# Optimization experiments

Hardware: AMD Instinct MI355X
Metric: run time of the kernel (lower is better)

The kernel has to match this reference:

```python
import math
import jax, jax.numpy as jnp
from jax import lax


D_MODEL = 1024
BATCH = 8
SEQ = 2048
DEPTH = 4

N_A_LAYERS = DEPTH // 2
N_B_LAYERS = DEPTH - N_A_LAYERS
POOL_WINDOWS = (2, 4, 8, 16)
N_POOL_GROUPS = len(POOL_WINDOWS)
POOL_GROUP = D_MODEL // N_POOL_GROUPS
HEAD_DIM = 64
N_HEADS = D_MODEL // HEAD_DIM
MOBA_BLOCK = 256
MOBA_TOPK = 3
Q_BLOCK = 128
NUM_BUCKETS = 32
MAX_DISTANCE = 128
D_FF = -(-8 * D_MODEL // (3 * 256)) * 256
EPS = 1e-6


def rmsnorm(x, g):
    xf = x.astype(jnp.float32)
    y = xf * lax.rsqrt(jnp.mean(xf * xf, axis=-1, keepdims=True) + EPS)
    return (y * g.astype(jnp.float32)).astype(x.dtype)


def pool_mixer(h, w, scale):
    B, T, D = h.shape
    hf = h.astype(jnp.float32)
    csum = jnp.concatenate([jnp.zeros((B, 1, D), jnp.float32), jnp.cumsum(hf, axis=1)], axis=1)
    t = jnp.arange(T)
    outs = []
    for g, win in enumerate(POOL_WINDOWS):
        sl = slice(g * POOL_GROUP, (g + 1) * POOL_GROUP)
        start = jnp.maximum(t + 1 - win, 0)
        cnt = (t + 1 - start).astype(jnp.float32)
        window_sum = csum[:, 1:, sl] - jnp.take(csum[:, :, sl], start, axis=1)
        outs.append(window_sum / cnt[None, :, None] - hf[:, :, sl])
    d = jnp.stack(outs, axis=2).astype(h.dtype)
    y = jnp.einsum('btgc,gce->btge', d, w).reshape(B, T, D)
    return y * scale


def swiglu(h, w_gate_up, w_down):
    gu = h @ w_gate_up
    gate, up = jnp.split(gu, 2, axis=-1)
    return (jax.nn.silu(gate) * up) @ w_down


def rel_bucket(n):
    max_exact = NUM_BUCKETS // 2
    nf = jnp.maximum(n, max_exact).astype(jnp.float32)
    large = max_exact + (jnp.log(nf / max_exact) / math.log(MAX_DISTANCE / max_exact)
                         * (NUM_BUCKETS - max_exact)).astype(jnp.int32)
    large = jnp.minimum(large, NUM_BUCKETS - 1)
    return jnp.where(n < max_exact, n, large)


def shared_kv(x, g, w_kv):
    B, T, D = x.shape
    h = rmsnorm(x, g)
    kv = h @ w_kv
    k, v = jnp.split(kv, 2, axis=-1)
    n_blocks = -(-T // MOBA_BLOCK)
    pad = n_blocks * MOBA_BLOCK - T

    def to_blocks(a):
        a = a.reshape(B, T, N_HEADS, HEAD_DIM).transpose(0, 2, 1, 3)
        a = jnp.pad(a, ((0, 0), (0, 0), (0, pad), (0, 0)))
        return a.reshape(B, N_HEADS, n_blocks, MOBA_BLOCK, HEAD_DIM)

    k_blocks = to_blocks(k)
    v_blocks = to_blocks(v)
    k_mean = jnp.mean(k_blocks.astype(jnp.float32), axis=3).astype(k_blocks.dtype)
    return k_blocks, v_blocks, k_mean


def moba_attention(q, k_blocks, v_blocks, k_mean, rel_bias):
    B, T = q.shape[0], q.shape[1]
    n_q = T // Q_BLOCK
    n_blocks = k_blocks.shape[2]
    topk = min(MOBA_TOPK, n_blocks)
    scale = HEAD_DIM ** -0.5
    h_idx = jnp.arange(N_HEADS)[:, None, None]
    bias_t = rel_bias.T.astype(jnp.float32)
    q_blocks = q.transpose(0, 2, 1, 3).reshape(B, N_HEADS, n_q, Q_BLOCK, HEAD_DIM)
    q_blocks = q_blocks.transpose(0, 2, 1, 3, 4).reshape(B * n_q, N_HEADS, Q_BLOCK, HEAD_DIM)
    b_idx = jnp.repeat(jnp.arange(B), n_q)
    qb_idx = jnp.tile(jnp.arange(n_q), B)
    j_blk = jnp.arange(MOBA_BLOCK)

    def step(args):
        qblk, b, qb = args
        kb = k_blocks[b]
        vb = v_blocks[b]
        km = k_mean[b]
        qs = qb * Q_BLOCK
        own = qs // MOBA_BLOCK
        qpos = qs + jnp.arange(Q_BLOCK)
        gate = jnp.einsum('hqd,hnd->hqn', qblk, km).astype(jnp.float32)
        gate = jnp.where(jnp.arange(n_blocks)[None, None, :] < own, gate, -jnp.inf)
        _, sel = lax.top_k(gate, topk)
        sel_valid = jnp.arange(topk) < jnp.minimum(own, topk)
        k_sel = kb[h_idx, sel]
        v_sel = vb[h_idx, sel]
        s_sel = jnp.einsum('hqd,hqkjd->hqkj', qblk, k_sel).astype(jnp.float32) * scale
        kpos_sel = sel[..., None] * MOBA_BLOCK + j_blk
        k_own = lax.dynamic_index_in_dim(kb, own, axis=1, keepdims=False)
        v_own = lax.dynamic_index_in_dim(vb, own, axis=1, keepdims=False)
        s_own = jnp.einsum('hqd,hjd->hqj', qblk, k_own).astype(jnp.float32) * scale
        kpos_own = own * MOBA_BLOCK + j_blk
        L_sel = topk * MOBA_BLOCK
        s = jnp.concatenate([s_sel.reshape(N_HEADS, Q_BLOCK, L_sel), s_own], axis=-1)
        kpos = jnp.concatenate([kpos_sel.reshape(N_HEADS, Q_BLOCK, L_sel),
                                jnp.broadcast_to(kpos_own[None, None, :], (N_HEADS, Q_BLOCK, MOBA_BLOCK))], axis=-1)
        valid_sel = jnp.broadcast_to(sel_valid[None, None, :, None], (N_HEADS, Q_BLOCK, topk, MOBA_BLOCK)).reshape(N_HEADS, Q_BLOCK, L_sel)
        valid_own = jnp.broadcast_to(kpos_own[None, None, :] <= qpos[None, :, None], (N_HEADS, Q_BLOCK, MOBA_BLOCK))
        valid = jnp.concatenate([valid_sel, valid_own], axis=-1)
        bucket = rel_bucket(jnp.maximum(qpos[None, :, None] - kpos, 0))
        bias = bias_t[h_idx, bucket]
        s = jnp.where(valid, s + bias, -jnp.inf)
        p = jax.nn.softmax(s, axis=-1).astype(vb.dtype)
        p_sel = p[..., :L_sel].reshape(N_HEADS, Q_BLOCK, topk, MOBA_BLOCK)
        p_own = p[..., L_sel:]
        return (jnp.einsum('hqkj,hqkjd->hqd', p_sel, v_sel)
                + jnp.einsum('hqj,hjd->hqd', p_own, v_own))

    o = lax.map(step, (q_blocks, b_idx, qb_idx))
    o = o.reshape(B, n_q, N_HEADS, Q_BLOCK, HEAD_DIM).transpose(0, 1, 3, 2, 4)
    return o.reshape(B, T, D_MODEL)


def setup_inputs(seed: int = 0) -> dict:
    key = jax.random.key(seed)
    ks = jax.random.split(key, 14)
    f32 = jnp.float32
    nrm = lambda k, shape: jax.random.normal(k, shape, f32)
    x = nrm(ks[0], (BATCH, SEQ, D_MODEL))
    norm_mixer = 1.0 + 0.05 * nrm(ks[1], (DEPTH, D_MODEL))
    norm_ffn = 1.0 + 0.05 * nrm(ks[2], (DEPTH, D_MODEL))
    pool_w = nrm(ks[3], (N_A_LAYERS, N_POOL_GROUPS, POOL_GROUP, POOL_GROUP)) * POOL_GROUP ** -0.5
    pool_scale = 1.0 + 0.05 * nrm(ks[4], (N_A_LAYERS, D_MODEL))
    kv_norm = 1.0 + 0.05 * nrm(ks[5], (D_MODEL,))
    w_kv = nrm(ks[6], (D_MODEL, 2 * D_MODEL)) * D_MODEL ** -0.5
    w_q = nrm(ks[7], (N_B_LAYERS, D_MODEL, D_MODEL)) * D_MODEL ** -0.5
    w_o = nrm(ks[8], (N_B_LAYERS, D_MODEL, D_MODEL)) * D_MODEL ** -0.5
    rel_bias = 0.5 * nrm(ks[9], (NUM_BUCKETS, N_HEADS))
    w_gate_up = nrm(ks[10], (DEPTH, D_MODEL, 2 * D_FF)) * D_MODEL ** -0.5
    w_down = nrm(ks[11], (DEPTH, D_FF, D_MODEL)) * D_FF ** -0.5
    final_norm = 1.0 + 0.05 * nrm(ks[12], (D_MODEL,))
    return {'x': x, 'norm_mixer': norm_mixer, 'norm_ffn': norm_ffn, 'pool_w': pool_w,
            'pool_scale': pool_scale, 'kv_norm': kv_norm, 'w_kv': w_kv, 'w_q': w_q, 'w_o': w_o,
            'rel_bias': rel_bias, 'w_gate_up': w_gate_up, 'w_down': w_down, 'final_norm': final_norm}


def reference(x, norm_mixer, norm_ffn, pool_w, pool_scale, kv_norm, w_kv, w_q, w_o,
              rel_bias, w_gate_up, w_down, final_norm):
    B, T, D = x.shape
    k_blocks = v_blocks = k_mean = None
    for layer in range(DEPTH):
        if layer < N_A_LAYERS:
            x = x + pool_mixer(rmsnorm(x, norm_mixer[layer]), pool_w[layer], pool_scale[layer])
        else:
            j = layer - N_A_LAYERS
            if j == 0:
                k_blocks, v_blocks, k_mean = shared_kv(x, kv_norm, w_kv)
            h = rmsnorm(x, norm_mixer[layer])
            q = (h @ w_q[j]).reshape(B, T, N_HEADS, HEAD_DIM)
            o = moba_attention(q, k_blocks, v_blocks, k_mean, rel_bias)
            x = x + o @ w_o[j]
        x = x + swiglu(rmsnorm(x, norm_ffn[layer]), w_gate_up[layer], w_down[layer])
    return rmsnorm(x, final_norm)
```

## Files before the change

kernel.hip:

```cpp
#include <hip/hip_runtime.h>
#include <cstdio>
#include <cstdint>

#define LAS __attribute__((address_space(3)))
typedef unsigned short bf16_t;
typedef short bf16x8 __attribute__((ext_vector_type(8)));
typedef float f32x4 __attribute__((ext_vector_type(4)));
typedef unsigned u32x4 __attribute__((ext_vector_type(4)));
typedef unsigned u32x2 __attribute__((ext_vector_type(2)));
typedef float f32x2_t __attribute__((ext_vector_type(2)));
typedef __bf16 bf16x2_t __attribute__((ext_vector_type(2)));

constexpr int BATCH = 8, SEQ = 2048, D = 1024, M = BATCH * SEQ, DFF = 2816, NGU = 2 * DFF, NH = 16, HD = 64, NBLK = SEQ / 256;
constexpr float EPS = 1e-6f;
constexpr float QSCALE = 0.125f * 1.4426950408889634f;
constexpr float LOG2E = 1.4426950408889634f;

constexpr size_t MiB = 1u << 20;
constexpr size_t WS_CTL = 0;
constexpr size_t WS_KMP = 1 * MiB;
constexpr size_t WS_SS = 2 * MiB;
constexpr size_t WS_BIAS = 3 * MiB;
constexpr size_t WS_WPOOL = 4 * MiB;
constexpr size_t WS_WKVQ = 5 * MiB;
// ... 99 lines not shown
    const u32x2* xr = (const u32x2*)(XB + (size_t)row * D) + lane; f32x4* orow = (f32x4*)(out + (size_t)row * D) + lane; const f32x4* gr = (const f32x4*)g + lane;
#pragma unroll
    for (int j = 0; j < 4; ++j) { const u32x2 w = xr[64 * j]; const f32x4 gg = gr[64 * j]; const f32x4 v = (f32x4){bf_lo(w.x), bf_hi(w.x), bf_lo(w.y), bf_hi(w.y)}; orow[64 * j] = v * r * gg; }
}

struct Epi {
    const float* base; float* XF; bf16_t* XB; float* SS; bf16_t* ACT; bf16_t* Kb; bf16_t* Vb; bf16_t* Qb; float* KMP;
};
__device__ __forceinline__ float silu_mul(float g, float u) { return g * __builtin_amdgcn_rcpf(1.0f + __builtin_amdgcn_exp2f(g * -LOG2E)) * u; }

namespace pg8 {
#define PG8_LAS __attribute__((address_space(3)))
constexpr int BM = 256, BK = 64, HALF = 128, HTB = HALF * BK * 2  , STAGE_BYTES = 8 * HTB, NXCD = 8, WGM = 8;

#ifndef PG8_OLD_IMAGE
__host__ __device__ __forceinline__ int lds_byte(int r, int c) { return (r >> 3) * 1024 + (r & 7) * 128 + (((c >> 3) ^ ((r >> 1) & 7)) << 4) + (c & 7) * 2; }
__host__ __device__ __forceinline__ void stage_rc(int b, int& R, int& C) { const int st = b >> 10, sb = b & 1023, row = sb >> 7, chs = (sb >> 4) & 7; R = st * 8 + row; C = ((chs ^ ((R >> 1) & 7)) << 3) + ((sb & 15) >> 1); }
#else
__host__ __device__ __forceinline__ int lds_byte(int r, int c) { const int st = (r >> 4) * 2 + (c >> 5), rr = r & 15, cc = c & 31, ob = rr * 64 + cc * 2; return st * 1024 + (ob ^ (((ob >> 9) & 1) << 5)); }
__host__ __device__ __forceinline__ void stage_rc(int b, int& R, int& C) { const int st = b / 1024, sb = b % 1024, swz = sb ^ (((sb >> 9) & 1) << 5); R = (st >> 1) * 16 + swz / 64; C = (st & 1) * 32 + (swz % 64) / 2; }
#endif
__host__ __device__ __forceinline__ int perm32(int rho) { const int n = rho >> 4, i = rho & 15; return 8 * (i >> 2) + 4 * n + (i & 3); }

struct Unit { int pm, pn, hm; };
struct Gemm { const bf16_t* A; const bf16_t* Bt; int lda; int K; int N; int a_pn_cols; };

struct StaticOrder {
    int nM, nN, nwg, G, c;
    __device__ void init(int M_, int N_, int G_, int c_) { nM = M_ / BM; nN = N_ / BM; nwg = nM * nN; G = G_; c = c_; }
    __device__ bool next(int i, Unit& u) const {
        const long L = (long)i * G + c; if (L >= nwg) return false;
        int wgid = (int)L; { const int q = nwg / NXCD, r = nwg % NXCD, xcd = wgid % NXCD, off = wgid / NXCD; wgid = (xcd < r ? xcd * (q + 1) : r * (q + 1) + (xcd - r) * q) + off; }
        const int nig = WGM * nN, gid = wgid / nig, fm = gid * WGM, gsz = (nM - fm) < WGM ? (nM - fm) : WGM;
        u.pm = fm + ((wgid % nig) % gsz); u.pn = (wgid % nig) / gsz; u.hm = -1; return true;
    }
};
struct TailHalfOrder : StaticOrder {
    __device__ bool next(int i, Unit& u) const {
        const int full = nwg / G;
        if (i < full || 2 * (nwg % G) != G) return StaticOrder::next(i, u);
        if (i > full) return false;
        const int xcd = c % NXCD, k = c / NXCD, off = full * (G / NXCD) + (k >> 1);
        const int q = nwg / NXCD; int wgid = xcd * q + off;
        const int nig = WGM * nN, gid = wgid / nig, fm = gid * WGM, gsz = (nM - fm) < WGM ? (nM - fm) : WGM;
        u.pm = fm + ((wgid % nig) % gsz); u.pn = (wgid % nig) / gsz; u.hm = k & 1; return true;
    }
};

struct EpiResid {
    static constexpr bool PERM = true;
    static constexpr bool ACC_INIT = true;
    const bf16_t* XB; bf16_t* XBo; float* SS;
    float* fout; const float* gfin; float* slots; unsigned* cnt; int tid;
    __device__ __forceinline__ void operator()(const f32x4 (&acc)[2][2][4][2], const Unit& u, int wr, int wc, int fr, int fq) const {
        if (fout) { final_fused(acc, u, wr, wc, fr, fq); return; }
#pragma unroll
        for (int ai = 0; ai < 2; ++ai) rows(acc[ai], u, ai, wr, wc, fr, fq);
    }
    __device__ __forceinline__ void final_fused(const f32x4 (&acc)[2][2][4][2], const Unit& u, int wr, int wc, int fr, int fq) const {
        const int col0 = u.pn * BM + wc * 32 + 8 * fq;
        PG8_LAS float* P = (PG8_LAS float*)(131072 + 8192);
        PG8_LAS float* R = (PG8_LAS float*)(131072 + 8192 + 4096);
#pragma unroll
        for (int ai = 0; ai < 2; ++ai)
#pragma unroll
            for (int m = 0; m < 4; ++m) { const int rl = ai * HALF + wr * 64 + m * 16 + fr; const size_t off = (size_t)(u.pm * BM + rl) * D + col0; float ssq = 0.f;
#pragma unroll
                for (int bj = 0; bj < 2; ++bj) { const f32x4 a0 = acc[ai][bj][m][0], a1 = acc[ai][bj][m][1];
                    const float v0 = a0.x, v1 = a0.y, v2 = a0.z, v3 = a0.w, v4 = a1.x, v5 = a1.y, v6 = a1.z, v7 = a1.w;
                    ssq += ((v0 * v0 + v1 * v1) + (v2 * v2 + v3 * v3)) + ((v4 * v4 + v5 * v5) + (v6 * v6 + v7 * v7)); }
                ssq = xor32_sum(xor16_sum(ssq));
                if (fq == 0) P[rl * 4 + wc] = ssq; }
        asm volatile("s_waitcnt lgkmcnt(0)" ::: "memory"); __builtin_amdgcn_s_barrier(); asm volatile("" ::: "memory");
        if (tid < 256) { const float s = (P[tid * 4] + P[tid * 4 + 1]) + (P[tid * 4 + 2] + P[tid * 4 + 3]);
            __hip_atomic_store(slots + (size_t)(u.pm * BM + tid) * 4 + u.pn, s, __ATOMIC_RELAXED, __HIP_MEMORY_SCOPE_AGENT); }
        asm volatile("s_waitcnt vmcnt(0)" ::: "memory"); __builtin_amdgcn_s_barrier(); asm volatile("" ::: "memory");
        if (tid == 0) __hip_atomic_fetch_add(cnt + 64 * u.pm, 1u, __ATOMIC_RELAXED, __HIP_MEMORY_SCOPE_AGENT);
        if (tid < 64) { unsigned spins = 0;
            while ((unsigned)__builtin_amdgcn_readfirstlane((int)__hip_atomic_load(cnt + 64 * u.pm, __ATOMIC_RELAXED, __HIP_MEMORY_SCOPE_AGENT)) < 4u) { __builtin_amdgcn_s_sleep(2); if (++spins > (1u << 22)) break; } }
        asm volatile("s_waitcnt vmcnt(0) lgkmcnt(0)" ::: "memory"); __builtin_amdgcn_s_barrier(); asm volatile("" ::: "memory");
        if (tid < 256) { const float* sl = slots + (size_t)(u.pm * BM + tid) * 4; float s = 0.f;
#pragma unroll
            for (int t = 0; t < 4; ++t) s += __hip_atomic_load(sl + t, __ATOMIC_RELAXED, __HIP_MEMORY_SCOPE_AGENT);
            R[tid] = 1.0f / sqrtf(s * (1.0f / D) + EPS); }
        asm volatile("s_waitcnt vmcnt(0) lgkmcnt(0)" ::: "memory"); __builtin_amdgcn_s_barrier(); asm volatile("" ::: "memory");
        f32x4 g4[2][2];
#pragma unroll
        for (int bj = 0; bj < 2; ++bj) { g4[bj][0] = *(const f32x4*)(gfin + col0 + bj * HALF); g4[bj][1] = *(const f32x4*)(gfin + col0 + bj * HALF + 4); }
#pragma unroll
        for (int ai = 0; ai < 2; ++ai)
#pragma unroll
            for (int m = 0; m < 4; ++m) { const int rl = ai * HALF + wr * 64 + m * 16 + fr; const size_t off = (size_t)(u.pm * BM + rl) * D + col0; const float rs = R[rl];
#pragma unroll
                for (int bj = 0; bj < 2; ++bj) { const f32x4 o0 = acc[ai][bj][m][0] * rs, o1 = acc[ai][bj][m][1] * rs;
                    __builtin_nontemporal_store(o0 * g4[bj][0], (f32x4*)(fout + off + bj * HALF)); __builtin_nontemporal_store(o1 * g4[bj][1], (f32x4*)(fout + off + bj * HALF + 4)); } }
    }
    __device__ __forceinline__ void load_q(u32x4 (&xr)[4], const Unit& u, int ai, int bj, int wr, int wc, int fr, int fq) const {
        const int col0 = u.pn * BM + wc * 32 + 8 * fq + bj * HALF;
#pragma unroll
        for (int m = 0; m < 4; ++m) xr[m] = *(const u32x4*)(XB + (size_t)(u.pm * BM + ai * HALF + wr * 64 + m * 16 + fr) * D + col0);
    }
    static __device__ __forceinline__ void cvt_q(f32x4 (&a)[4][2], const u32x4 (&xr)[4]) {
#pragma unroll
        for (int m = 0; m < 4; ++m) { const u32x4 b = xr[m]; a[m][0] = (f32x4){bf_lo(b.x), bf_hi(b.x), bf_lo(b.y), bf_hi(b.y)}; a[m][1] = (f32x4){bf_lo(b.z), bf_hi(b.z), bf_lo(b.w), bf_hi(b.w)}; }
    }
    __device__ __forceinline__ void rows(const f32x4 (&a)[2][4][2], const Unit& u, int ai, int wr, int wc, int fr, int fq) const {
        const int col0 = u.pn * BM + wc * 32 + 8 * fq;
#pragma unroll
        for (int m = 0; m < 4; ++m) { const int row = u.pm * BM + ai * HALF + wr * 64 + m * 16 + fr; const size_t off = (size_t)row * D + col0; float ssq = 0.f;
#pragma unroll
            for (int bj = 0; bj < 2; ++bj) {
                const f32x4 a0 = a[bj][m][0], a1 = a[bj][m][1];
                u32x4 w; w.x = cvtpk(a0.x, a0.y); w.y = cvtpk(a0.z, a0.w); w.z = cvtpk(a1.x, a1.y); w.w = cvtpk(a1.z, a1.w);
                *(u32x4*)(XBo + off + bj * HALF) = w;
                const float r0 = bf_lo(w.x), r1 = bf_hi(w.x), r2 = bf_lo(w.y), r3 = bf_hi(w.y), r4 = bf_lo(w.z), r5 = bf_hi(w.z), r6 = bf_lo(w.w), r7 = bf_hi(w.w);
                ssq += ((r0 * r0 + r1 * r1) + (r2 * r2 + r3 * r3)) + ((r4 * r4 + r5 * r5) + (r6 * r6 + r7 * r7)); }
            ssq = xor32_sum(xor16_sum(ssq));
            if (fq == 0) SS[(size_t)row * 16 + u.pn * 4 + wc] = ssq; }
    }
};
constexpr int RSTD_TAB_OFF = 131072 + 4096, RSTD_TAG_OFF = RSTD_TAB_OFF + 1024;
__device__ __forceinline__ const PG8_LAS float* rstd_table(const float* SS, int pm, int tid) {
    PG8_LAS float* tab = (PG8_LAS float*)(RSTD_TAB_OFF); volatile PG8_LAS int* tag = (volatile PG8_LAS int*)(RSTD_TAG_OFF);
    if (*tag == pm) return tab;
    if (tid < 256) tab[tid] = row_rstd(SS, pm * BM + tid);
    asm volatile("s_waitcnt lgkmcnt(0)" ::: "memory"); __builtin_amdgcn_s_barrier(); asm volatile("" ::: "memory");
    if (tid == 0) *tag = pm;
    return tab;
}
__device__ __forceinline__ void rstd_table_reset(int tid) { if (tid == 0) *(volatile PG8_LAS int*)(RSTD_TAG_OFF) = -1; }
struct EpiSwiglu {
    static constexpr bool PERM = true; static constexpr bool ACC_INIT = false;
    bf16_t* ACT; const float* SS; int tid; int skip;
    __device__ __forceinline__ void operator()(const f32x4 (&acc)[2][2][4][2], const Unit& u, int wr, int wc, int fr, int fq) const {
        if (skip && SS[0] != 123456.75f) return;
        const int col0 = u.pn * HALF + wc * 32 + 8 * fq;
        const PG8_LAS float* tab = rstd_table(SS, u.pm, tid);
        const int nai = u.hm < 0 ? 2 : 1, rb = u.hm < 0 ? 0 : u.hm * HALF;
#pragma unroll
        for (int ai = 0; ai < 2; ++ai) if (ai < nai)
#pragma unroll
            for (int m = 0; m < 4; ++m) { const int rl = rb + ai * HALF + wr * 64 + m * 16 + fr, row = u.pm * BM + rl; const float rs = tab[rl];
                const f32x4 g0 = acc[ai][0][m][0] * rs, g1 = acc[ai][0][m][1] * rs, u0 = acc[ai][1][m][0] * rs, u1 = acc[ai][1][m][1] * rs;
                const f32x4 x0 = g0 * -LOG2E, x1 = g1 * -LOG2E;
                f32x4 e0, e1; e0.x = __builtin_amdgcn_exp2f(x0.x); e0.y = __builtin_amdgcn_exp2f(x0.y); e0.z = __builtin_amdgcn_exp2f(x0.z); e0.w = __builtin_amdgcn_exp2f(x0.w);
                e1.x = __builtin_amdgcn_exp2f(x1.x); e1.y = __builtin_amdgcn_exp2f(x1.y); e1.z = __builtin_amdgcn_exp2f(x1.z); e1.w = __builtin_amdgcn_exp2f(x1.w);
                const f32x4 d0 = e0 + 1.0f, d1 = e1 + 1.0f;
                f32x4 r0, r1; r0.x = __builtin_amdgcn_rcpf(d0.x); r0.y = __builtin_amdgcn_rcpf(d0.y); r0.z = __builtin_amdgcn_rcpf(d0.z); r0.w = __builtin_amdgcn_rcpf(d0.w);
                r1.x = __builtin_amdgcn_rcpf(d1.x); r1.y = __builtin_amdgcn_rcpf(d1.y); r1.z = __builtin_amdgcn_rcpf(d1.z); r1.w = __builtin_amdgcn_rcpf(d1.w);
                const f32x4 o0 = (g0 * u0) * r0, o1 = (g1 * u1) * r1;
                u32x4 w; w.x = cvtpk(o0.x, o0.y); w.y = cvtpk(o0.z, o0.w); w.z = cvtpk(o1.x, o1.y); w.w = cvtpk(o1.z, o1.w);
                st16_wt(ACT + (size_t)row * DFF + col0, w); }
    }
};
struct EpiKVQ {
    static constexpr bool PERM = true; static constexpr bool ACC_INIT = false;
    bf16_t* Kb; bf16_t* Qb; float* KMP; const float* SS; int pn_off; int tid;
    __device__ __forceinline__ void operator()(const f32x4 (&acc)[2][2][4][2], const Unit& u, int wr, int wc, int fr, int fq) const {
        const int tile = u.pn + pn_off, t = tile >> 2, col0 = (tile & 3) * BM + wc * 32 + 8 * fq;
        const PG8_LAS float* tab = rstd_table(SS, u.pm, tid);
        bf16_t* dst = (t == 2) ? Qb : Kb + (size_t)t * ((size_t)M * D);
#pragma unroll
        for (int ai = 0; ai < 2; ++ai) {
            f32x4 cs[2][2];
#pragma unroll
            for (int bj = 0; bj < 2; ++bj)
#pragma unroll
                for (int n = 0; n < 2; ++n) cs[bj][n] = (f32x4){0.f, 0.f, 0.f, 0.f};
#pragma unroll
            for (int m = 0; m < 4; ++m) { const int rl = ai * HALF + wr * 64 + m * 16 + fr, row = u.pm * BM + rl; const float rs = tab[rl];
#pragma unroll
                for (int bj = 0; bj < 2; ++bj) { const f32x4 v0 = acc[ai][bj][m][0] * rs, v1 = acc[ai][bj][m][1] * rs; cs[bj][0] = cs[bj][0] + v0; cs[bj][1] = cs[bj][1] + v1;
                    u32x4 w; w.x = cvtpk(v0.x, v0.y); w.y = cvtpk(v0.z, v0.w); w.z = cvtpk(v1.x, v1.y); w.w = cvtpk(v1.z, v1.w);
                    *(u32x4*)(dst + (size_t)row * D + col0 + bj * HALF) = w; } }
            if (t == 0) {
#pragma unroll
                for (int bj = 0; bj < 2; ++bj)
#pragma unroll
                    for (int n = 0; n < 2; ++n) { f32x4 c = cs[bj][n];
                        c.x = row16_sum(c.x); c.y = row16_sum(c.y); c.z = row16_sum(c.z); c.w = row16_sum(c.w);
                        if (fr == 0) *(f32x4*)(KMP + ((size_t)u.pm * 4 + 2 * ai + wr) * D + col0 + bj * HALF + 4 * n) = c; }
            }
        }
// ... 8 lines not shown
#pragma unroll
    for (int i = 0; i < 2; ++i) { int R, C; stage_rc(tid * 16 + i * 8192, R, C); const int Rb = Epi::PERM ? ((R & ~31) + perm32(R & 31)) : R;
        voffA[i] = (unsigned)(R * lda + C) * 2u; voffB[i] = (unsigned)(Rb * K + C) * 2u; }
    const size_t kstep = (size_t)(BK * 2);
    const size_t hstepA = (size_t)HALF * lda * 2, hstepB = (size_t)HALF * K * 2;
    const size_t tstepA = 2 * hstepA, tstepB = 2 * hstepB;
    const size_t pnA = (size_t)g.a_pn_cols * 2;
    const unsigned ldsw = (unsigned)wid * 1024u;
    const int aoff[2] = {lds_byte(wr * 64 + fr, fq * 8), lds_byte(wr * 64 + fr, fq * 8 + 32)}, boff[2] = {lds_byte(wc * 32 + fr, fq * 8), lds_byte(wc * 32 + fr, fq * 8 + 32)};
#define PG8_SA(b, h) (((b) * 2 + (h)) * HTB)
#define PG8_SB(b, h) ((4 + (b) * 2 + (h)) * HTB)
#define PG8_STAGE(bufoff, gbase, voff) do { _Pragma("unroll") for (int _i = 0; _i < 2; ++_i) \
        __builtin_amdgcn_global_load_lds((const unsigned*)((const char*)(gbase) + (voff)[_i]), (PG8_LAS unsigned*)(lds + (bufoff) + ldsw + _i * 8192), 16, 0, 0); } while (0)
#define PG8_LDA(dst, b, h) do { _Pragma("unroll") for (int m = 0; m < 4; ++m) _Pragma("unroll") for (int k = 0; k < 2; ++k) dst[m][k] = *(const PG8_LAS bf16x8*)(lds + PG8_SA(b, h) + aoff[k] + m * 2048); } while (0)
#define PG8_LDB(dst, b, h) do { _Pragma("unroll") for (int n = 0; n < 2; ++n) _Pragma("unroll") for (int k = 0; k < 2; ++k) dst[n][k] = *(const PG8_LAS bf16x8*)(lds + PG8_SB(b, h) + boff[k] + n * 2048); } while (0)
#define PG8_MMA(ai, bj, At, Bt) do { __builtin_amdgcn_s_setprio(1); _Pragma("unroll") for (int m = 0; m < 4; ++m) _Pragma("unroll") for (int n = 0; n < 2; ++n) _Pragma("unroll") for (int k = 0; k < 2; ++k) \
        acc[ai][bj][m][n] = __builtin_amdgcn_mfma_f32_16x16x32_bf16(Bt[n][k], At[m][k], acc[ai][bj][m][n], 0, 0, 0); __builtin_amdgcn_s_setprio(0); } while (0)
#define PG8_WAIT_V(n) asm volatile("s_waitcnt vmcnt(" #n ")" ::: "memory")
#define PG8_WAIT_L(n) asm volatile("s_waitcnt lgkmcnt(" #n ")" ::: "memory")
#define PG8_BAR __builtin_amdgcn_s_barrier()
#define PG8_SCHED __builtin_amdgcn_sched_barrier(0)
    Unit cur, nxt; int ui = 0;
    if (!S.next(0, cur)) return;
    f32x4 acc[2][2][4][2];
    u32x4 xr[2][2][4];
    if constexpr (Epi::ACC_INIT) {
#pragma unroll
        for (int a = 0; a < 2; ++a)
#pragma unroll
            for (int b = 0; b < 2; ++b) E.load_q(xr[a][b], cur, a, b, wr, wc, fr, fq);
        PG8_SCHED;
    } else {
#pragma unroll
    for (int a = 0; a < 2; ++a)
#pragma unroll
        for (int b = 0; b < 2; ++b)
#pragma unroll
            for (int m = 0; m < 4; ++m)
#pragma unroll
                for (int n = 0; n < 2; ++n) acc[a][b][m][n] = (f32x4){0.f, 0.f, 0.f, 0.f};
    }
    bf16x8 At[4][2], B0[2][2], B1[2][2];
    const char* cA = (const char*)g.A + (size_t)cur.pm * tstepA + (size_t)cur.pn * pnA + (cur.hm > 0 ? hstepA : 0); const char* cB = (const char*)g.Bt + (size_t)cur.pn * tstepB;
    size_t chs = cur.hm < 0 ? hstepA : 0;
    PG8_STAGE(PG8_SB(0, 0), cB, voffB); PG8_STAGE(PG8_SB(0, 1), cB + hstepB, voffB); PG8_STAGE(PG8_SA(0, 0), cA, voffA); PG8_STAGE(PG8_SA(0, 1), cA + chs, voffA);
    if (wr == 1) PG8_BAR;
    PG8_WAIT_V(2); PG8_BAR;
    PG8_STAGE(PG8_SB(1, 0), cB + kstep, voffB); PG8_STAGE(PG8_SA(1, 0), cA + kstep, voffA); PG8_STAGE(PG8_SB(1, 1), cB + hstepB + kstep, voffB);
    PG8_WAIT_V(6); PG8_BAR;
    if constexpr (Epi::ACC_INIT) {
#pragma unroll
        for (int a = 0; a < 2; ++a)
#pragma unroll
            for (int b = 0; b < 2; ++b) Epi::cvt_q(acc[a][b], xr[a][b]);
        PG8_SCHED;
    }
    for (;;) {
        const bool has_next = S.next(ui + 1, nxt);
        const char* nA = has_next ? (const char*)g.A + (size_t)nxt.pm * tstepA + (size_t)nxt.pn * pnA + (nxt.hm > 0 ? hstepA : 0) : cA; const char* nB = has_next ? (const char*)g.Bt + (size_t)nxt.pn * tstepB : cB;
        const size_t nhs = has_next ? (nxt.hm < 0 ? hstepA : 0) : chs; const bool fullu = cur.hm < 0;
        for (int t = 0; t < nt; t += 2) {
            const bool last = (t == nt - 2);
            const char* a1 = cA + (size_t)(t + 1) * kstep;
            const char* a2 = last ? nA : cA + (size_t)(t + 2) * kstep; const char* b2 = last ? nB : cB + (size_t)(t + 2) * kstep;
            const char* a3 = a2 + kstep; const char* b3 = b2 + kstep;
            PG8_LDB(B0, 0, 0); PG8_LDB(B1, 0, 1); PG8_SCHED; PG8_LDA(At, 0, 0); PG8_STAGE(PG8_SA(1, 1), a1 + chs, voffA);
            PG8_WAIT_V(8); PG8_WAIT_L(0); PG8_BAR; PG8_MMA(0, 0, At, B0); PG8_MMA(0, 1, At, B1); PG8_BAR; PG8_SCHED;
            PG8_LDA(At, 0, 1); PG8_STAGE(PG8_SB(0, 0), b2, voffB); PG8_STAGE(PG8_SB(0, 1), b2 + hstepB, voffB); PG8_STAGE(PG8_SA(0, 0), a2, voffA);
            PG8_WAIT_V(8); PG8_WAIT_L(0); PG8_BAR; if (fullu) { PG8_MMA(1, 0, At, B0); PG8_MMA(1, 1, At, B1); } PG8_BAR; PG8_SCHED;
            PG8_LDB(B0, 1, 0); PG8_LDB(B1, 1, 1); PG8_SCHED; PG8_LDA(At, 1, 0); PG8_STAGE(PG8_SA(0, 1), a2 + (last ? nhs : chs), voffA);
            PG8_WAIT_V(8); PG8_WAIT_L(0); PG8_BAR; PG8_MMA(0, 0, At, B0); PG8_MMA(0, 1, At, B1); PG8_BAR; PG8_SCHED;
            PG8_LDA(At, 1, 1); PG8_STAGE(PG8_SB(1, 0), b3, voffB); PG8_STAGE(PG8_SB(1, 1), b3 + hstepB, voffB); PG8_STAGE(PG8_SA(1, 0), a3, voffA);
            PG8_WAIT_V(8); PG8_WAIT_L(0); PG8_BAR; if (fullu) { PG8_MMA(1, 0, At, B0); PG8_MMA(1, 1, At, B1); } PG8_BAR; PG8_SCHED;
        }
        if (wr == 0) PG8_BAR;
        E(acc, cur, wr, wc, fr, fq);
        if (!has_next) break;
        if constexpr (Epi::ACC_INIT) {
#pragma unroll
            for (int a = 0; a < 2; ++a)
#pragma unroll
                for (int b = 0; b < 2; ++b) { E.load_q(xr[a][b], nxt, a, b, wr, wc, fr, fq); Epi::cvt_q(acc[a][b], xr[a][b]); }
        } else {
#pragma unroll
        for (int a = 0; a < 2; ++a)
#pragma unroll
            for (int b = 0; b < 2; ++b)
#pragma unroll
                for (int m = 0; m < 4; ++m)
#pragma unroll
                    for (int n = 0; n < 2; ++n) acc[a][b][m][n] = (f32x4){0.f, 0.f, 0.f, 0.f};
        }
        cur = nxt; cA = nA; cB = nB; chs = nhs; ++ui;
        if (wr == 1) PG8_BAR;
    }
    PG8_WAIT_V(0);
    PG8_BAR;
#undef PG8_SA
#undef PG8_SB
#undef PG8_STAGE
#undef PG8_LDA
#undef PG8_LDB
#undef PG8_MMA
#undef PG8_WAIT_V
#undef PG8_WAIT_L
#undef PG8_BAR
#undef PG8_SCHED
}
}
namespace poolf {
using namespace pg8;
template <int W> __device__ __forceinline__ void build_d(PG8_LAS unsigned char* lds, const bf16_t* X, const float* SS, int pm, int g, int ai, int wid, int lane) {
    constexpr int NR = 16 + W - 1;
    const int hw = lane >> 5, l32 = lane & 31;
    const int bq = pm >> 3, t0 = (pm & 7) * 256 + 128 * ai + 16 * wid;
// ... 28 lines not shown
        const char* cB = (const char*)Wp + (size_t)u.pn * 256 * K * 2;
        for (int ai = 0; ai < 2; ++ai) {
            int lane = lane0; asm volatile("" : "+v"(lane)); const int fr = lane & 15, fq = lane >> 4, tidl = wid * 64 + lane;
            unsigned voffB[2];
#pragma unroll
            for (int i = 0; i < 2; ++i) { int R, C; stage_rc(tidl * 16 + i * 8192, R, C); const int Rb = (R & ~31) + perm32(R & 31); voffB[i] = (unsigned)(Rb * K + C) * 2u; }
#pragma unroll
            for (int kt = 0; kt < 4; ++kt)
#pragma unroll
                for (int i = 0; i < 2; ++i)
                    __builtin_amdgcn_global_load_lds((const unsigned*)(cB + (size_t)kt * (BK * 2) + voffB[i]), (PG8_LAS unsigned*)(lds + (4 + kt) * HTB + ldsw + i * 8192), 16, 0, 0);
            build_d_dispatch(lds, XB, SS, u.pm, u.pn, ai, wid, lane);
            const int aoff[2] = {lds_byte(wr * 64 + fr, fq * 8), lds_byte(wr * 64 + fr, fq * 8 + 32)}, boff[2] = {lds_byte(wc * 32 + fr, fq * 8), lds_byte(wc * 32 + fr, fq * 8 + 32)};
            f32x4 acc[2][4][2];
#pragma unroll
            for (int bj = 0; bj < 2; ++bj) {
                if (bj == 1) {
#pragma unroll
                    for (int kt = 0; kt < 4; ++kt)
#pragma unroll
                        for (int i = 0; i < 2; ++i)
                            __builtin_amdgcn_global_load_lds((const unsigned*)(cB + (size_t)HALF * K * 2 + (size_t)kt * (BK * 2) + voffB[i]), (PG8_LAS unsigned*)(lds + (4 + kt) * HTB + ldsw + i * 8192), 16, 0, 0);
                }
                u32x4 xr[4]; E.load_q(xr, u, ai, bj, wr, wc, fr, fq);
                asm volatile("s_waitcnt vmcnt(0) lgkmcnt(0)" ::: "memory"); __builtin_amdgcn_s_barrier(); asm volatile("" ::: "memory");
                EpiResid::cvt_q(acc[bj], xr);
#pragma unroll
                for (int kt = 0; kt < 4; ++kt) {
                    bf16x8 At[4][2], Bt[2][2];
#pragma unroll
                    for (int n = 0; n < 2; ++n)
#pragma unroll
                        for (int k = 0; k < 2; ++k) Bt[n][k] = *(const PG8_LAS bf16x8*)(lds + (4 + kt) * HTB + boff[k] + n * 2048);
#pragma unroll
                    for (int m = 0; m < 4; ++m)
#pragma unroll
                        for (int k = 0; k < 2; ++k) At[m][k] = *(const PG8_LAS bf16x8*)(lds + kt * HTB + aoff[k] + m * 2048);
#pragma unroll
                    for (int m = 0; m < 4; ++m)
#pragma unroll
                        for (int n = 0; n < 2; ++n)
#pragma unroll
                            for (int k = 0; k < 2; ++k) acc[bj][m][n] = __builtin_amdgcn_mfma_f32_16x16x32_bf16(Bt[n][k], At[m][k], acc[bj][m][n], 0, 0, 0);
                }
                asm volatile("s_waitcnt lgkmcnt(0)" ::: "memory"); __builtin_amdgcn_s_barrier(); asm volatile("" ::: "memory");
            }
            E.rows(acc, u, ai, wr, wc, fr, fq);
        }
    }
// ... 392 lines not shown
            const int t = blockIdx.x * (NWAVES * 64) + tid;
            if (t < NH * 128) { const int h = t >> 7, d = t & 127; biasT[t] = (p.rel_bias[rel_bucket(d) * NH + h] - p.rel_bias[31 * NH + h]) * LOG2E; }
        } else if (kind == K_POOL) { PHASE_TID;
            const int ib = layer;
            const bf16_t* XBi = (const bf16_t*)(ws + (ib ? WS_K : WS_XB)); const float* SSi = (const float*)(ws + (ib ? WS_SS2 : WS_SS));
            pg8::EpiResid E; E.XB = XBi; E.XBo = (bf16_t*)(ws + (ib ? WS_XB : WS_K)); E.SS = (float*)(ws + (ib ? WS_SS : WS_SS2)); E.fout = nullptr; E.gfin = nullptr; E.slots = nullptr; E.cnt = nullptr; E.tid = tid;
            if (rep > 0) { E.XBo = (bf16_t*)(ws + WS_DUMMY); E.SS = (float*)(ws + WS_DUMMY); }
            pg8::StaticOrder S; S.init(M, D, G, (int)blockIdx.x);
            poolf::pool_phase(lds + RING_OFF, XBi, SSi, (const bf16_t*)(ws + WS_WPOOL) + (size_t)layer * 262144, S, E, tid);
        } else if (kind == K_WO || kind == K_DOWN) { PHASE_TID;
            pg8::Gemm g; pg8::EpiResid E; E.XB = XB; E.XBo = XB; E.SS = SS; g.N = D; g.a_pn_cols = 0; E.fout = nullptr; E.gfin = nullptr; E.slots = nullptr; E.cnt = nullptr; E.tid = tid;
            if (kind == K_DOWN && layer == 3 && rep == 0 && !(PROBE_EXTRA > 0 && ph >= 17)) { E.fout = ka->p.out; E.gfin = ka->p.final_norm; E.slots = (float*)(ws + WS_SS2); E.cnt = (unsigned*)(ws + WS_CTL) + CW_FIN; }
            if (kind == K_WO) { g.A = Ob; g.lda = D; g.Bt = (const bf16_t*)(ws + WS_WO) + (size_t)(layer - 2) * D * D; g.K = D; }
            else { g.A = ACT; g.lda = DFF; g.Bt = (const bf16_t*)(ws + WS_WDN) + (size_t)layer * WDN_STRIDE; g.K = DFF; }
            if (rep > 0 || (PROBE_EXTRA > 0 && ph >= 17)) { E.XBo = (bf16_t*)(ws + WS_DUMMY); E.SS = (float*)(ws + WS_DUMMY); }
            pg8::StaticOrder S; S.init(M, g.N, G, (int)blockIdx.x);
            pg8::gemm_phase<pg8::EpiResid, pg8::StaticOrder>(lds + RING_OFF, g, S, E, tid);
        } else if (kind == K_UP) { PHASE_TID;
            pg8::Gemm g; g.A = XB; g.lda = D; g.Bt = (const bf16_t*)(ws + WS_WGU) + (size_t)layer * WGU_STRIDE; g.K = D; g.N = NGU; g.a_pn_cols = 0;
            pg8::EpiSwiglu E; E.ACT = ACT; E.SS = SS; E.tid = tid; E.skip = 0;
#if defined(REP_VARIANT)
            if (rep > 0) { E.skip = 1; E.ACT = (bf16_t*)(ws + WS_DUMMY); }
#endif
            pg8::rstd_table_reset(tid);
            pg8::TailHalfOrder S; S.init(M, g.N, G, (int)blockIdx.x);
            pg8::gemm_phase<pg8::EpiSwiglu, pg8::TailHalfOrder>(lds + RING_OFF, g, S, E, tid);
        } else if (kind == K_QGEMM) { PHASE_TID;
            pg8::Gemm g; g.A = XB; g.lda = D; g.K = D; g.a_pn_cols = 0;
            pg8::EpiKVQ E; E.Kb = Kb; E.Qb = Qb; E.KMP = KMP; E.SS = SS; E.tid = tid;
            if (layer == 2) { g.Bt = (const bf16_t*)(ws + WS_WKVQ); g.N = 3 * D; E.pn_off = 0; } else { g.Bt = (const bf16_t*)(ws + WS_WQ1); g.N = D; E.pn_off = 8; }
            pg8::rstd_table_reset(tid);
            pg8::StaticOrder S; S.init(M, g.N, G, (int)blockIdx.x);
            pg8::gemm_phase<pg8::EpiKVQ, pg8::StaticOrder>(lds + RING_OFF, g, S, E, tid);
        } else if (kind == K_ATTN) { PHASE_TID;
#if NAIVE_ATTN
            const int hw = blockIdx.x * 2 + (tid >> 8), NHW = G * 2;
            for (int w = hw; w < BATCH * NH * 4; w += NHW) { const int bh = w >> 2, s = w & 3;
                attn_naive_unit(Qb, Kb, Vb, KMP, biasT, Ob, bh >> 4, bh & 15, s, tid & 255);
                attn_naive_unit(Qb, Kb, Vb, KMP, biasT, Ob, bh >> 4, bh & 15, 7 - s, tid & 255); }
#else
            const int bx = blockIdx.x, vcu = (G % 8 == 0) ? (bx % 8) * (G / 8) + bx / 8 : bx;
            for (int u2 = 2 * vcu; u2 < BATCH * NH * 8; u2 += (u2 & 1) ? 2 * G - 1 : 1) { const int pp = u2 >> 1, bh = pp >> 2, s = pp & 3, own = (u2 & 1) ? 7 - s : s;
#if defined(REP_VARIANT)
                if (rep > 0) attn_body::attn_unit<8, true>(bh >> 4, bh & 15, own, (const attn_body::bf16*)Qb, (const attn_body::bf16*)Kb, (const attn_body::bf16*)Vb, (attn_body::bf16*)(ws + WS_DUMMY), KMP, biasT, (char*)lds_raw + RING_OFF, wave); else
#endif
                attn_body::attn_unit<8>(bh >> 4, bh & 15, own, (const attn_body::bf16*)Qb, (const attn_body::bf16*)Kb, (const attn_body::bf16*)Vb, (attn_body::bf16*)Ob, KMP, biasT, (char*)lds_raw + RING_OFF, wave); }
#endif
        }
        if (rep + 1 < reps) xcd_barrier(bar, IS_T0);
        }
        if (multi && ph + 1 < hi) { xcd_barrier(bar, IS_T0); if (REP_KIND == 100) xcd_barrier(bar, IS_T0); }
    }
}

extern "C" void kernel_launch(void* const* d_in, const int* in_sizes, int n_in, void* d_out, int out_size, void* d_ws, size_t ws_size, hipStream_t stream) {
    static int grid = 0;
    if (grid == 0) {
        if (n_in != 13 || in_sizes[0] != M * D || out_size != M * D || ws_size < ((REP_KIND >= 0 || PROBE_EXTRA > 0) ? WS_DUMMY + 64 * MiB : WS_END)) {
            fprintf(stderr, "kernel_launch: unexpected shapes (n_in %d, in0 %d, out %d, ws %zu); nothing launched\n", n_in, n_in > 0 ? in_sizes[0] : -1, out_size, ws_size); grid = -1; return; }
        int dev = 0, cus = 0, per_cu = 0;
        if (hipGetDevice(&dev) != hipSuccess || hipDeviceGetAttribute(&cus, hipDeviceAttributeMultiprocessorCount, dev) != hipSuccess) { fprintf(stderr, "kernel_launch: device query failed\n"); grid = -1; return; }
        if (hipFuncSetAttribute((const void*)mk_fwd, hipFuncAttributeMaxDynamicSharedMemorySize, LDS_BYTES) != hipSuccess) { fprintf(stderr, "kernel_launch: hipFuncSetAttribute failed\n"); grid = -1; return; }
        if (hipOccupancyMaxActiveBlocksPerMultiprocessor(&per_cu, (const void*)mk_fwd, NWAVES * 64, LDS_BYTES) != hipSuccess || per_cu < 1) {
            fprintf(stderr, "kernel_launch: occupancy query reports %d workgroups per CU; nothing launched\n", per_cu); (void)hipGetLastError(); grid = -1; return; }
        grid = cus;
        if (grid > 256) grid = 256;
    }
    if (grid < 0) return;
    if (hipMemsetAsync((char*)d_ws + WS_CTL, 0, 1 * MiB, stream) != hipSuccess) { fprintf(stderr, "kernel_launch: hipMemsetAsync failed\n"); return; }
    Args a{};
    a.p.x = (const float*)d_in[0]; a.p.norm_mixer = (const float*)d_in[1]; a.p.norm_ffn = (const float*)d_in[2]; a.p.pool_w = (const float*)d_in[3]; a.p.pool_scale = (const float*)d_in[4];
    a.p.kv_norm = (const float*)d_in[5]; a.p.w_kv = (const float*)d_in[6]; a.p.w_q = (const float*)d_in[7]; a.p.w_o = (const float*)d_in[8]; a.p.rel_bias = (const float*)d_in[9];
    a.p.w_gate_up = (const float*)d_in[10]; a.p.w_down = (const float*)d_in[11]; a.p.final_norm = (const float*)d_in[12];
    a.p.out = (float*)d_out; a.p.ws = (unsigned char*)d_ws;
    a.ph_lo = 0; a.ph_hi = N_PHASES;
    hipLaunchKernelGGL(mk_fwd, dim3(grid), dim3(NWAVES * 64), LDS_BYTES, stream, a);
    const hipError_t le = hipPeekAtLastError();
    if (le != hipSuccess) fprintf(stderr, "kernel_launch: launch failed: %s\n", hipGetErrorName(le));
}
```

Measured before the change: 1.526 ms.

## Prefetch per-unit RMS rstd tables and move residual add into GEMM epilogue

Removes the lazy per-tile rstd table build in the SwiGLU and KVQ GEMM epilogues, which needed a barrier whenever the row tile changed. Instead it preloads the sum-of-squares partials for up to six upcoming units into registers before the main loop and writes all their rstd values to LDS at the prologue. The residual GEMM no longer seeds its accumulators with the bf16 residual before the K loop; it adds the residual inside the epilogue, which frees accumulator-init registers and loads but puts residual loads on the epilogue path. The launch now requires at least 256 CUs because the rstd slots are sized for a fixed unit count.

```diff
diff --git a/kernel.hip b/kernel.hip
--- a/kernel.hip
+++ b/kernel.hip
@@ -145,7 +145,7 @@
 #endif
 __host__ __device__ __forceinline__ int perm32(int rho) { const int n = rho >> 4, i = rho & 15; return 8 * (i >> 2) + 4 * n + (i & 3); }
 
-struct Unit { int pm, pn, hm; };
+struct Unit { int pm, pn, hm, ui; };
 struct Gemm { const bf16_t* A; const bf16_t* Bt; int lda; int K; int N; int a_pn_cols; };
 
 struct StaticOrder {
@@ -155,7 +155,7 @@
         const long L = (long)i * G + c; if (L >= nwg) return false;
         int wgid = (int)L; { const int q = nwg / NXCD, r = nwg % NXCD, xcd = wgid % NXCD, off = wgid / NXCD; wgid = (xcd < r ? xcd * (q + 1) : r * (q + 1) + (xcd - r) * q) + off; }
         const int nig = WGM * nN, gid = wgid / nig, fm = gid * WGM, gsz = (nM - fm) < WGM ? (nM - fm) : WGM;
-        u.pm = fm + ((wgid % nig) % gsz); u.pn = (wgid % nig) / gsz; u.hm = -1; return true;
+        u.pm = fm + ((wgid % nig) % gsz); u.pn = (wgid % nig) / gsz; u.hm = -1; u.ui = i; return true;
     }
 };
 struct TailHalfOrder : StaticOrder {
@@ -166,13 +166,12 @@
         const int xcd = c % NXCD, k = c / NXCD, off = full * (G / NXCD) + (k >> 1);
         const int q = nwg / NXCD; int wgid = xcd * q + off;
         const int nig = WGM * nN, gid = wgid / nig, fm = gid * WGM, gsz = (nM - fm) < WGM ? (nM - fm) : WGM;
-        u.pm = fm + ((wgid % nig) % gsz); u.pn = (wgid % nig) / gsz; u.hm = k & 1; return true;
+        u.pm = fm + ((wgid % nig) % gsz); u.pn = (wgid % nig) / gsz; u.hm = k & 1; u.ui = i; return true;
     }
 };
 
 struct EpiResid {
-    static constexpr bool PERM = true;
-    static constexpr bool ACC_INIT = true;
+    static constexpr bool PERM = true; static constexpr bool RSTD_PRE = false;
     const bf16_t* XB; bf16_t* XBo; float* SS;
     float* fout; const float* gfin; float* slots; unsigned* cnt; int tid;
     __device__ __forceinline__ void operator()(const f32x4 (&acc)[2][2][4][2], const Unit& u, int wr, int wc, int fr, int fq) const {
@@ -189,8 +188,8 @@
 #pragma unroll
             for (int m = 0; m < 4; ++m) { const int rl = ai * HALF + wr * 64 + m * 16 + fr; const size_t off = (size_t)(u.pm * BM + rl) * D + col0; float ssq = 0.f;
 #pragma unroll
-                for (int bj = 0; bj < 2; ++bj) { const f32x4 a0 = acc[ai][bj][m][0], a1 = acc[ai][bj][m][1];
-                    const float v0 = a0.x, v1 = a0.y, v2 = a0.z, v3 = a0.w, v4 = a1.x, v5 = a1.y, v6 = a1.z, v7 = a1.w;
+                for (int bj = 0; bj < 2; ++bj) { const u32x4 b = *(const u32x4*)(XB + off + bj * HALF); const f32x4 a0 = acc[ai][bj][m][0], a1 = acc[ai][bj][m][1];
+                    const float v0 = bf_lo(b.x) + a0.x, v1 = bf_hi(b.x) + a0.y, v2 = bf_lo(b.y) + a0.z, v3 = bf_hi(b.y) + a0.w, v4 = bf_lo(b.z) + a1.x, v5 = bf_hi(b.z) + a1.y, v6 = bf_lo(b.w) + a1.z, v7 = bf_hi(b.w) + a1.w;
                     ssq += ((v0 * v0 + v1 * v1) + (v2 * v2 + v3 * v3)) + ((v4 * v4 + v5 * v5) + (v6 * v6 + v7 * v7)); }
                 ssq = xor32_sum(xor16_sum(ssq));
                 if (fq == 0) P[rl * 4 + wc] = ssq; }
@@ -215,50 +214,65 @@
 #pragma unroll
             for (int m = 0; m < 4; ++m) { const int rl = ai * HALF + wr * 64 + m * 16 + fr; const size_t off = (size_t)(u.pm * BM + rl) * D + col0; const float rs = R[rl];
 #pragma unroll
-                for (int bj = 0; bj < 2; ++bj) { const f32x4 o0 = acc[ai][bj][m][0] * rs, o1 = acc[ai][bj][m][1] * rs;
+                for (int bj = 0; bj < 2; ++bj) { const u32x4 b = *(const u32x4*)(XB + off + bj * HALF); const f32x4 a0 = acc[ai][bj][m][0], a1 = acc[ai][bj][m][1];
+                    f32x4 o0, o1; o0.x = (bf_lo(b.x) + a0.x) * rs; o0.y = (bf_hi(b.x) + a0.y) * rs; o0.z = (bf_lo(b.y) + a0.z) * rs; o0.w = (bf_hi(b.y) + a0.w) * rs;
+                    o1.x = (bf_lo(b.z) + a1.x) * rs; o1.y = (bf_hi(b.z) + a1.y) * rs; o1.z = (bf_lo(b.w) + a1.z) * rs; o1.w = (bf_hi(b.w) + a1.w) * rs;
                     __builtin_nontemporal_store(o0 * g4[bj][0], (f32x4*)(fout + off + bj * HALF)); __builtin_nontemporal_store(o1 * g4[bj][1], (f32x4*)(fout + off + bj * HALF + 4)); } }
-    }
-    __device__ __forceinline__ void load_q(u32x4 (&xr)[4], const Unit& u, int ai, int bj, int wr, int wc, int fr, int fq) const {
-        const int col0 = u.pn * BM + wc * 32 + 8 * fq + bj * HALF;
-#pragma unroll
-        for (int m = 0; m < 4; ++m) xr[m] = *(const u32x4*)(XB + (size_t)(u.pm * BM + ai * HALF + wr * 64 + m * 16 + fr) * D + col0);
-    }
-    static __device__ __forceinline__ void cvt_q(f32x4 (&a)[4][2], const u32x4 (&xr)[4]) {
-#pragma unroll
-        for (int m = 0; m < 4; ++m) { const u32x4 b = xr[m]; a[m][0] = (f32x4){bf_lo(b.x), bf_hi(b.x), bf_lo(b.y), bf_hi(b.y)}; a[m][1] = (f32x4){bf_lo(b.z), bf_hi(b.z), bf_lo(b.w), bf_hi(b.w)}; }
     }
     __device__ __forceinline__ void rows(const f32x4 (&a)[2][4][2], const Unit& u, int ai, int wr, int wc, int fr, int fq) const {
         const int col0 = u.pn * BM + wc * 32 + 8 * fq;
-#pragma unroll
-        for (int m = 0; m < 4; ++m) { const int row = u.pm * BM + ai * HALF + wr * 64 + m * 16 + fr; const size_t off = (size_t)row * D + col0; float ssq = 0.f;
-#pragma unroll
-            for (int bj = 0; bj < 2; ++bj) {
-                const f32x4 a0 = a[bj][m][0], a1 = a[bj][m][1];
-                u32x4 w; w.x = cvtpk(a0.x, a0.y); w.y = cvtpk(a0.z, a0.w); w.z = cvtpk(a1.x, a1.y); w.w = cvtpk(a1.z, a1.w);
-                *(u32x4*)(XBo + off + bj * HALF) = w;
-                const float r0 = bf_lo(w.x), r1 = bf_hi(w.x), r2 = bf_lo(w.y), r3 = bf_hi(w.y), r4 = bf_lo(w.z), r5 = bf_hi(w.z), r6 = bf_lo(w.w), r7 = bf_hi(w.w);
-                ssq += ((r0 * r0 + r1 * r1) + (r2 * r2 + r3 * r3)) + ((r4 * r4 + r5 * r5) + (r6 * r6 + r7 * r7)); }
-            ssq = xor32_sum(xor16_sum(ssq));
-            if (fq == 0) SS[(size_t)row * 16 + u.pn * 4 + wc] = ssq; }
+        {
+#ifdef EPI_BATCH
+            u32x4 xb[4][2];
+#pragma unroll
+            for (int m = 0; m < 4; ++m)
+#pragma unroll
+                for (int bj = 0; bj < 2; ++bj) xb[m][bj] = *(const u32x4*)(XB + (size_t)(u.pm * BM + ai * HALF + wr * 64 + m * 16 + fr) * D + col0 + bj * HALF);
+            __builtin_amdgcn_sched_barrier(0);
+#endif
+#pragma unroll
+            for (int m = 0; m < 4; ++m) { const int row = u.pm * BM + ai * HALF + wr * 64 + m * 16 + fr; const size_t off = (size_t)row * D + col0; float ssq = 0.f;
+#pragma unroll
+                for (int bj = 0; bj < 2; ++bj) {
+#ifdef EPI_BATCH
+                    const u32x4 b = xb[m][bj];
+#else
+                    const u32x4 b = *(const u32x4*)(XB + off + bj * HALF);
+#endif
+                    const f32x4 a0 = a[bj][m][0], a1 = a[bj][m][1];
+                    u32x4 w; w.x = cvtpk(bf_lo(b.x) + a0.x, bf_hi(b.x) + a0.y); w.y = cvtpk(bf_lo(b.y) + a0.z, bf_hi(b.y) + a0.w);
+                    w.z = cvtpk(bf_lo(b.z) + a1.x, bf_hi(b.z) + a1.y); w.w = cvtpk(bf_lo(b.w) + a1.z, bf_hi(b.w) + a1.w);
+                    *(u32x4*)(XBo + off + bj * HALF) = w;
+                    const float r0 = bf_lo(w.x), r1 = bf_hi(w.x), r2 = bf_lo(w.y), r3 = bf_hi(w.y), r4 = bf_lo(w.z), r5 = bf_hi(w.z), r6 = bf_lo(w.w), r7 = bf_hi(w.w);
+                    ssq += ((r0 * r0 + r1 * r1) + (r2 * r2 + r3 * r3)) + ((r4 * r4 + r5 * r5) + (r6 * r6 + r7 * r7)); }
+                ssq = xor32_sum(xor16_sum(ssq));
+                if (fq == 0) SS[(size_t)row * 16 + u.pn * 4 + wc] = ssq; }
+        }
     }
 };
-constexpr int RSTD_TAB_OFF = 131072 + 4096, RSTD_TAG_OFF = RSTD_TAB_OFF + 1024;
-__device__ __forceinline__ const PG8_LAS float* rstd_table(const float* SS, int pm, int tid) {
-    PG8_LAS float* tab = (PG8_LAS float*)(RSTD_TAB_OFF); volatile PG8_LAS int* tag = (volatile PG8_LAS int*)(RSTD_TAG_OFF);
-    if (*tag == pm) return tab;
-    if (tid < 256) tab[tid] = row_rstd(SS, pm * BM + tid);
-    asm volatile("s_waitcnt lgkmcnt(0)" ::: "memory"); __builtin_amdgcn_s_barrier(); asm volatile("" ::: "memory");
-    if (tid == 0) *tag = pm;
-    return tab;
-}
-__device__ __forceinline__ void rstd_table_reset(int tid) { if (tid == 0) *(volatile PG8_LAS int*)(RSTD_TAG_OFF) = -1; }
+constexpr int RSTD_TAB_OFF = 131072 + 4096, RSTD_SLOTS = 6;
+struct RstdPre { f32x4 v[RSTD_SLOTS / 2][4]; bool ok[RSTD_SLOTS / 2]; };
+template <class Sched> __device__ __forceinline__ void rstd_pre_load(RstdPre& P, const float* SS, const Sched& S, int wid, int tid) {
+#pragma unroll
+    for (int k = 0; k < RSTD_SLOTS / 2; ++k) { Unit t; P.ok[k] = S.next(2 * k + (wid >> 2), t); const int pm = P.ok[k] ? t.pm : 0;
+        const f32x4* p = (const f32x4*)(SS + (size_t)(pm * BM + (tid & 255)) * 16);
+#pragma unroll
+        for (int q = 0; q < 4; ++q) P.v[k][q] = p[q]; }
+}
+__device__ __forceinline__ void rstd_pre_store(const RstdPre& P, int wid, int tid) {
+    PG8_LAS float* tab = (PG8_LAS float*)(RSTD_TAB_OFF);
+#pragma unroll
+    for (int k = 0; k < RSTD_SLOTS / 2; ++k) { const f32x4 a = P.v[k][0], b = P.v[k][1], c = P.v[k][2], d = P.v[k][3];
+        const float s = (((a.x + a.y) + (a.z + a.w)) + ((b.x + b.y) + (b.z + b.w))) + (((c.x + c.y) + (c.z + c.w)) + ((d.x + d.y) + (d.z + d.w)));
+        if (P.ok[k]) tab[(2 * k + (wid >> 2)) * 256 + (tid & 255)] = 1.0f / sqrtf(s * (1.0f / D) + EPS); }
+}
 struct EpiSwiglu {
-    static constexpr bool PERM = true; static constexpr bool ACC_INIT = false;
+    static constexpr bool PERM = true; static constexpr bool RSTD_PRE = true;
     bf16_t* ACT; const float* SS; int tid; int skip;
     __device__ __forceinline__ void operator()(const f32x4 (&acc)[2][2][4][2], const Unit& u, int wr, int wc, int fr, int fq) const {
         if (skip && SS[0] != 123456.75f) return;
         const int col0 = u.pn * HALF + wc * 32 + 8 * fq;
-        const PG8_LAS float* tab = rstd_table(SS, u.pm, tid);
+        const PG8_LAS float* tab = (const PG8_LAS float*)(RSTD_TAB_OFF) + u.ui * 256;
         const int nai = u.hm < 0 ? 2 : 1, rb = u.hm < 0 ? 0 : u.hm * HALF;
 #pragma unroll
         for (int ai = 0; ai < 2; ++ai) if (ai < nai)
@@ -277,11 +291,11 @@
     }
 };
 struct EpiKVQ {
-    static constexpr bool PERM = true; static constexpr bool ACC_INIT = false;
+    static constexpr bool PERM = true; static constexpr bool RSTD_PRE = true;
     bf16_t* Kb; bf16_t* Qb; float* KMP; const float* SS; int pn_off; int tid;
     __device__ __forceinline__ void operator()(const f32x4 (&acc)[2][2][4][2], const Unit& u, int wr, int wc, int fr, int fq) const {
         const int tile = u.pn + pn_off, t = tile >> 2, col0 = (tile & 3) * BM + wc * 32 + 8 * fq;
-        const PG8_LAS float* tab = rstd_table(SS, u.pm, tid);
+        const PG8_LAS float* tab = (const PG8_LAS float*)(RSTD_TAB_OFF) + u.ui * 256;
         bf16_t* dst = (t == 2) ? Qb : Kb + (size_t)t * ((size_t)M * D);
 #pragma unroll
         for (int ai = 0; ai < 2; ++ai) {
@@ -336,15 +350,8 @@
 #define PG8_SCHED __builtin_amdgcn_sched_barrier(0)
     Unit cur, nxt; int ui = 0;
     if (!S.next(0, cur)) return;
+    RstdPre RP; if constexpr (Epi::RSTD_PRE) { rstd_pre_load(RP, E.SS, S, wid, tid); PG8_SCHED; }
     f32x4 acc[2][2][4][2];
-    u32x4 xr[2][2][4];
-    if constexpr (Epi::ACC_INIT) {
-#pragma unroll
-        for (int a = 0; a < 2; ++a)
-#pragma unroll
-            for (int b = 0; b < 2; ++b) E.load_q(xr[a][b], cur, a, b, wr, wc, fr, fq);
-        PG8_SCHED;
-    } else {
 #pragma unroll
     for (int a = 0; a < 2; ++a)
 #pragma unroll
@@ -353,7 +360,6 @@
             for (int m = 0; m < 4; ++m)
 #pragma unroll
                 for (int n = 0; n < 2; ++n) acc[a][b][m][n] = (f32x4){0.f, 0.f, 0.f, 0.f};
-    }
     bf16x8 At[4][2], B0[2][2], B1[2][2];
     const char* cA = (const char*)g.A + (size_t)cur.pm * tstepA + (size_t)cur.pn * pnA + (cur.hm > 0 ? hstepA : 0); const char* cB = (const char*)g.Bt + (size_t)cur.pn * tstepB;
     size_t chs = cur.hm < 0 ? hstepA : 0;
@@ -362,13 +368,7 @@
     PG8_WAIT_V(2); PG8_BAR;
     PG8_STAGE(PG8_SB(1, 0), cB + kstep, voffB); PG8_STAGE(PG8_SA(1, 0), cA + kstep, voffA); PG8_STAGE(PG8_SB(1, 1), cB + hstepB + kstep, voffB);
     PG8_WAIT_V(6); PG8_BAR;
-    if constexpr (Epi::ACC_INIT) {
-#pragma unroll
-        for (int a = 0; a < 2; ++a)
-#pragma unroll
-            for (int b = 0; b < 2; ++b) Epi::cvt_q(acc[a][b], xr[a][b]);
-        PG8_SCHED;
-    }
+    if constexpr (Epi::RSTD_PRE) { rstd_pre_store(RP, wid, tid); PG8_SCHED; }
     for (;;) {
         const bool has_next = S.next(ui + 1, nxt);
         const char* nA = has_next ? (const char*)g.A + (size_t)nxt.pm * tstepA + (size_t)nxt.pn * pnA + (nxt.hm > 0 ? hstepA : 0) : cA; const char* nB = has_next ? (const char*)g.Bt + (size_t)nxt.pn * tstepB : cB;
@@ -390,12 +390,6 @@
         if (wr == 0) PG8_BAR;
         E(acc, cur, wr, wc, fr, fq);
         if (!has_next) break;
-        if constexpr (Epi::ACC_INIT) {
-#pragma unroll
-            for (int a = 0; a < 2; ++a)
-#pragma unroll
-                for (int b = 0; b < 2; ++b) { E.load_q(xr[a][b], nxt, a, b, wr, wc, fr, fq); Epi::cvt_q(acc[a][b], xr[a][b]); }
-        } else {
 #pragma unroll
         for (int a = 0; a < 2; ++a)
 #pragma unroll
@@ -404,7 +398,6 @@
                 for (int m = 0; m < 4; ++m)
 #pragma unroll
                     for (int n = 0; n < 2; ++n) acc[a][b][m][n] = (f32x4){0.f, 0.f, 0.f, 0.f};
-        }
         cur = nxt; cA = nA; cB = nB; chs = nhs; ++ui;
         if (wr == 1) PG8_BAR;
     }
@@ -479,9 +472,11 @@
                         for (int i = 0; i < 2; ++i)
                             __builtin_amdgcn_global_load_lds((const unsigned*)(cB + (size_t)HALF * K * 2 + (size_t)kt * (BK * 2) + voffB[i]), (PG8_LAS unsigned*)(lds + (4 + kt) * HTB + ldsw + i * 8192), 16, 0, 0);
                 }
-                u32x4 xr[4]; E.load_q(xr, u, ai, bj, wr, wc, fr, fq);
                 asm volatile("s_waitcnt vmcnt(0) lgkmcnt(0)" ::: "memory"); __builtin_amdgcn_s_barrier(); asm volatile("" ::: "memory");
-                EpiResid::cvt_q(acc[bj], xr);
+#pragma unroll
+                for (int m = 0; m < 4; ++m)
+#pragma unroll
+                    for (int n = 0; n < 2; ++n) acc[bj][m][n] = (f32x4){0.f, 0.f, 0.f, 0.f};
 #pragma unroll
                 for (int kt = 0; kt < 4; ++kt) {
                     bf16x8 At[4][2], Bt[2][2];
@@ -920,14 +915,12 @@
 #if defined(REP_VARIANT)
             if (rep > 0) { E.skip = 1; E.ACT = (bf16_t*)(ws + WS_DUMMY); }
 #endif
-            pg8::rstd_table_reset(tid);
             pg8::TailHalfOrder S; S.init(M, g.N, G, (int)blockIdx.x);
             pg8::gemm_phase<pg8::EpiSwiglu, pg8::TailHalfOrder>(lds + RING_OFF, g, S, E, tid);
         } else if (kind == K_QGEMM) { PHASE_TID;
             pg8::Gemm g; g.A = XB; g.lda = D; g.K = D; g.a_pn_cols = 0;
             pg8::EpiKVQ E; E.Kb = Kb; E.Qb = Qb; E.KMP = KMP; E.SS = SS; E.tid = tid;
             if (layer == 2) { g.Bt = (const bf16_t*)(ws + WS_WKVQ); g.N = 3 * D; E.pn_off = 0; } else { g.Bt = (const bf16_t*)(ws + WS_WQ1); g.N = D; E.pn_off = 8; }
-            pg8::rstd_table_reset(tid);
             pg8::StaticOrder S; S.init(M, g.N, G, (int)blockIdx.x);
             pg8::gemm_phase<pg8::EpiKVQ, pg8::StaticOrder>(lds + RING_OFF, g, S, E, tid);
         } else if (kind == K_ATTN) { PHASE_TID;
@@ -961,8 +954,8 @@
         if (hipFuncSetAttribute((const void*)mk_fwd, hipFuncAttributeMaxDynamicSharedMemorySize, LDS_BYTES) != hipSuccess) { fprintf(stderr, "kernel_launch: hipFuncSetAttribute failed\n"); grid = -1; return; }
         if (hipOccupancyMaxActiveBlocksPerMultiprocessor(&per_cu, (const void*)mk_fwd, NWAVES * 64, LDS_BYTES) != hipSuccess || per_cu < 1) {
             fprintf(stderr, "kernel_launch: occupancy query reports %d workgroups per CU; nothing launched\n", per_cu); (void)hipGetLastError(); grid = -1; return; }
-        grid = cus;
-        if (grid > 256) grid = 256;
+        if (cus < 256) { fprintf(stderr, "kernel_launch: %d CUs; this kernel's unit tables are sized for 256 workgroups; nothing launched\n", cus); grid = -1; return; }
+        grid = 256;
     }
     if (grid < 0) return;
     if (hipMemsetAsync((char*)d_ws + WS_CTL, 0, 1 * MiB, stream) != hipSuccess) { fprintf(stderr, "kernel_launch: hipMemsetAsync failed\n"); return; }
```

After: 1.524 ms. Within noise of the previous version (-0.1%).
